# Kernel tuning notes

Measured on AMD Instinct MI355X. Metric: run time of the kernel, lower is better.

## Reference

```python
"""Hybrid streaming-encoder trunk: DEPTH layers, each a single adaLN-conditioned,
pre-RMSNormed mixer sub-layer. Two parallel token-mixer branches (short gated
causal convolution, differential attention with QK-norm + rotary under a
block-causal chunk mask) read the same normalised input. Each branch has a
Mamba-style SiLU gate path and is projected to D_MODEL. The branches are merged
by per-channel sigmoid gates computed from the input, followed by one output
projection and an adaLN-gated residual add.

Inputs:  x (BATCH, SEQ, D_MODEL) float32, c (BATCH, D_MODEL) float32,
         per-layer parameters stacked on a leading DEPTH axis.
Output:  (BATCH, SEQ, D_MODEL)
"""
import math
import jax, jax.numpy as jnp
from jax import lax

D_MODEL = 2048
BATCH = 1
SEQ = 8192
DEPTH = 4

CHUNK = 64
Q_BLOCK = 128
D_CONV = 1024
CONV_WIDTH = 3
N_HEADS = 8
HEAD_DIM = 64
V_DIM = 2 * HEAD_DIM
D_ATTN = N_HEADS * V_DIM
ROPE_THETA = 10000.0
EPS = 1e-6
LAMBDA_STD = 0.1
D_IN = 4 * D_CONV + 4 * D_ATTN + 2 * D_MODEL


def rms_norm(x, g):
    xf = x.astype(jnp.float32)
    y = xf * lax.rsqrt(jnp.mean(xf * xf, axis=-1, keepdims=True) + EPS)
    return (y * g.astype(jnp.float32)).astype(x.dtype)


def split_columns(p, sizes):
    outs, start = [], 0
    for s in sizes:
        outs.append(p[..., start:start + s])
        start += s
    return outs


def rope(x, pos):
    half = HEAD_DIM // 2
    inv = ROPE_THETA ** (-jnp.arange(half, dtype=jnp.float32) / half)
    ang = pos.astype(jnp.float32)[:, None] * inv[None, :]
    cos = jnp.cos(ang)[None, :, None, None, :]
    sin = jnp.sin(ang)[None, :, None, None, :]
    xf = x.astype(jnp.float32)
    x1, x2 = xf[..., :half], xf[..., half:]
    out = jnp.concatenate([x1 * cos - x2 * sin, x2 * cos + x1 * sin], axis=-1)
    return out.astype(x.dtype)


def short_conv_branch(u, b_gate, c_gate, z, conv_w, w_out):
    v = c_gate * u
    y = lax.conv_general_dilated(
        v, conv_w[:, None, :], window_strides=(1,),
        padding=((CONV_WIDTH - 1, 0),),
        dimension_numbers=("NWC", "WIO", "NWC"),
        feature_group_count=D_CONV)
    return (b_gate * y * jax.nn.silu(z)) @ w_out


def diff_attention(q, k, v, lam, lambda_init, subln_g):
    bsz, seq = q.shape[0], q.shape[1]
    scale = HEAD_DIM ** -0.5
    k_chunk = jnp.arange(seq) // CHUNK

    def block(i):
        start = i * Q_BLOCK
        qb = lax.dynamic_slice_in_dim(q, start, Q_BLOCK, axis=1)
        s = jnp.einsum("bqhcd,bkhcd->bhcqk", qb, k,
                       preferred_element_type=jnp.float32) * scale
        q_chunk = (start + jnp.arange(Q_BLOCK)) // CHUNK
        mask = k_chunk[None, :] <= q_chunk[:, None]
        s = jnp.where(mask, s, -jnp.inf)
        p = jax.nn.softmax(s, axis=-1)
        a = p[:, :, 0] - lam * p[:, :, 1]
        return jnp.einsum("bhqk,bkhe->bqhe", a.astype(v.dtype), v)

    out = lax.map(block, jnp.arange(seq // Q_BLOCK))
    out = jnp.moveaxis(out, 0, 1).reshape(bsz, seq, N_HEADS, V_DIM)
    out = rms_norm(out, subln_g) * (1.0 - lambda_init)
    return out.reshape(bsz, seq, D_ATTN)


def setup_inputs(seed: int = 0) -> dict:
    key = jax.random.key(seed)
    ks = jax.random.split(key, 18)
    f32 = jnp.float32
    n = lambda k, shape, s: jax.random.normal(k, shape, f32) * s
    return {
        "x": n(ks[0], (BATCH, SEQ, D_MODEL), 1.0),
        "c": n(ks[1], (BATCH, D_MODEL), 1.0),
        "ada_w": n(ks[2], (DEPTH, D_MODEL, 3 * D_MODEL), D_MODEL ** -0.5),
        "ada_b": n(ks[3], (DEPTH, 3 * D_MODEL), 0.01),
        "norm_g": 1.0 + n(ks[4], (DEPTH, D_MODEL), 0.01),
        "w_in": n(ks[5], (DEPTH, D_MODEL, D_IN), D_MODEL ** -0.5),
        "conv_w": n(ks[6], (DEPTH, CONV_WIDTH, D_CONV), CONV_WIDTH ** -0.5),
        "w_conv_out": n(ks[7], (DEPTH, D_CONV, D_MODEL), D_CONV ** -0.5),
        "q_norm_g": 1.0 + n(ks[8], (DEPTH, HEAD_DIM), 0.01),
        "k_norm_g": 1.0 + n(ks[9], (DEPTH, HEAD_DIM), 0.01),
        "lam_q1": n(ks[10], (DEPTH, HEAD_DIM), LAMBDA_STD),
        "lam_k1": n(ks[11], (DEPTH, HEAD_DIM), LAMBDA_STD),
        "lam_q2": n(ks[12], (DEPTH, HEAD_DIM), LAMBDA_STD),
        "lam_k2": n(ks[13], (DEPTH, HEAD_DIM), LAMBDA_STD),
        "subln_g": 1.0 + n(ks[14], (DEPTH, V_DIM), 0.01),
        "w_attn_out": n(ks[15], (DEPTH, D_ATTN, D_MODEL), D_ATTN ** -0.5),
        "w_o": n(ks[16], (DEPTH, D_MODEL, D_MODEL), D_MODEL ** -0.5),
    }


def reference(x, c, ada_w, ada_b, norm_g, w_in, conv_w, w_conv_out, q_norm_g, k_norm_g,
              lam_q1, lam_k1, lam_q2, lam_k2, subln_g, w_attn_out, w_o):
    bsz, seq = x.shape[0], x.shape[1]
    pos = jnp.arange(seq)
    c_act = jax.nn.silu(c)
    sizes = [D_CONV] * 4 + [D_ATTN] * 4 + [D_MODEL] * 2
    for l in range(DEPTH):
        mod = c_act @ ada_w[l] + ada_b[l]
        shift, scale, gate = jnp.split(mod, 3, axis=-1)
        h = rms_norm(x, norm_g[l]) * (1.0 + scale[:, None, :]) + shift[:, None, :]

        proj = h @ w_in[l]
        u, bg, cg, za, q, k, v, zb, ga, gb = split_columns(proj, sizes)

        y_conv = short_conv_branch(u, bg, cg, za, conv_w[l], w_conv_out[l])

        q = rope(rms_norm(q.reshape(bsz, seq, N_HEADS, 2, HEAD_DIM), q_norm_g[l]), pos)
        k = rope(rms_norm(k.reshape(bsz, seq, N_HEADS, 2, HEAD_DIM), k_norm_g[l]), pos)
        v = v.reshape(bsz, seq, N_HEADS, V_DIM)
        lambda_init = 0.8 - 0.6 * math.exp(-0.3 * l)
        lam = (jnp.exp(jnp.sum(lam_q1[l].astype(jnp.float32) * lam_k1[l].astype(jnp.float32)))
               - jnp.exp(jnp.sum(lam_q2[l].astype(jnp.float32) * lam_k2[l].astype(jnp.float32)))
               + lambda_init)
        o_attn = diff_attention(q, k, v, lam, lambda_init, subln_g[l])
        y_attn = (o_attn * jax.nn.silu(zb)) @ w_attn_out[l]

        merged = jax.nn.sigmoid(ga) * y_conv + jax.nn.sigmoid(gb) * y_attn
        x = x + gate[:, None, :] * (merged @ w_o[l])
    return x
```

## Files before the change

kernel.hip:

```cpp
#include <hip/hip_runtime.h>
#include <hip/hip_cooperative_groups.h>
#include <cstdio>
#include <cstdint>
namespace cg = cooperative_groups;
#ifndef MK_MULTI
#define MK_MULTI 0
#endif
namespace pg8 {
#define PG8_LAS __attribute__((address_space(3)))
typedef unsigned short bf16_t;
typedef short bf16x8 __attribute__((ext_vector_type(8)));
typedef float f32x4 __attribute__((ext_vector_type(4)));
typedef unsigned u32x4 __attribute__((ext_vector_type(4)));
constexpr int BM = 256, BK = 64, HALF = 128, HTB = HALF * BK * 2  , STAGE_BYTES = 8 * HTB, NXCD = 8, WGM = 8;

__host__ __device__ __forceinline__ int lds_byte(int r, int c) { const int st = (r >> 4) * 2 + (c >> 5), rr = r & 15, cc = c & 31, ob = rr * 64 + cc * 2; return st * 1024 + (ob ^ (((ob >> 9) & 1) << 5)); }
__host__ __device__ __forceinline__ void stage_rc(int b, int& R, int& C) { const int st = b / 1024, sb = b % 1024, swz = sb ^ (((sb >> 9) & 1) << 5); R = (st >> 1) * 16 + swz / 64; C = (st & 1) * 32 + (swz % 64) / 2; }
__host__ __device__ __forceinline__ int perm32(int rho) { const int n = rho >> 4, i = rho & 15; return 8 * (i >> 2) + 4 * n + (i & 3); }

struct Unit { int pm, pn; };
struct Gemm { const bf16_t* A; const bf16_t* Bt; int M, N, K; };

struct StaticOrder {
    int nM, nN, nwg, G, c;
    __host__ __device__ void init(int M, int N, int G_, int c_) { nM = M / BM; nN = N / BM; nwg = nM * nN; G = G_; c = c_; }
    __host__ __device__ bool next(int i, Unit& u) const {
        const long L = (long)i * G + c; if (L >= nwg) return false;
        int wgid = (int)L; { const int q = nwg / NXCD, r = nwg % NXCD, xcd = wgid % NXCD, off = wgid / NXCD; wgid = (xcd < r ? xcd * (q + 1) : r * (q + 1) + (xcd - r) * q) + off; }
        const int nig = WGM * nN, gid = wgid / nig, fm = gid * WGM, gsz = (nM - fm) < WGM ? (nM - fm) : WGM;
        u.pm = fm + ((wgid % nig) % gsz); u.pn = (wgid % nig) / gsz; return true;
    }
    __device__ __forceinline__ void a_ready(const Unit&) const {}
    __device__ __forceinline__ void done(const Unit&) const {}
};

__device__ __forceinline__ unsigned cvt_pk_bf16(float lo, float hi) { unsigned r; asm volatile("v_cvt_pk_bf16_f32 %0, %1, %2" : "=v"(r) : "v"(lo), "v"(hi)); return r; }
__device__ __forceinline__ float bf_lo(unsigned w) { return __uint_as_float(w << 16); }
__device__ __forceinline__ float bf_hi(unsigned w) { return __uint_as_float(w & 0xffff0000u); }
__device__ __forceinline__ float fexp2(float x) { return __builtin_amdgcn_exp2f(x); }
__device__ __forceinline__ float frcp(float x) { return __builtin_amdgcn_rcpf(x); }
constexpr float L2E = 1.4426950408889634f;
__device__ __forceinline__ float silu_f(float x) { return x * frcp(1.0f + fexp2(-x * L2E)); }
__device__ __forceinline__ u32x4 pack8(const f32x4 a, const f32x4 b) { u32x4 w; w.x = cvt_pk_bf16(a[0], a[1]); w.y = cvt_pk_bf16(a[2], a[3]); w.z = cvt_pk_bf16(b[0], b[1]); w.w = cvt_pk_bf16(b[2], b[3]); return w; }

struct InProjEpi {
    static constexpr bool PERM = true, AFTER_DRAIN = false;
    bf16_t *Q, *Kb, *V, *VG, *GG, *ZB, *R, *SB; const float* qg; const float* kg; const float* rope; float qscale;
    __device__ __forceinline__ void operator()(const f32x4 (&acc)[2][2][4][2], const Unit& u, int wr, int wc, int fr, int fq) const {
        const int pn = u.pn; const int row0 = u.pm * BM + wr * 64 + fr;
        if (pn < 16) {
            const bool bz = pn >= 8; const int jt = pn & 7; bf16_t* out = bz ? GG : VG; const int col = jt * 128 + wc * 32 + 8 * fq;
#pragma unroll
            for (int ai = 0; ai < 2; ++ai)
#pragma unroll
                for (int m = 0; m < 4; ++m) { const int row = row0 + ai * HALF + m * 16;
                    f32x4 a0 = acc[ai][0][m][0], a1 = acc[ai][0][m][1], b0 = acc[ai][1][m][0], b1 = acc[ai][1][m][1];
                    if (bz) {
#pragma unroll
                        for (int j = 0; j < 4; ++j) { b0[j] = silu_f(b0[j]); b1[j] = silu_f(b1[j]); } }
                    *(u32x4*)(out + (size_t)row * 1024 + col) = pack8(a0 * b0, a1 * b1); }
        } else if (pn < 24) {
            const bool isk = pn >= 20; const int jt = (pn - 16) & 3; const float* gw = isk ? kg : qg; bf16_t* out = isk ? Kb : Q;
            const int d0 = 8 * fq; const int colbase = 64 * (4 * jt + wc) + d0; const float sc = isk ? 1.0f : qscale;
            const f32x4 gl0 = *(const f32x4*)(gw + d0), gl1 = *(const f32x4*)(gw + d0 + 4), gh0 = *(const f32x4*)(gw + 32 + d0), gh1 = *(const f32x4*)(gw + 32 + d0 + 4);
#pragma unroll
            for (int ai = 0; ai < 2; ++ai)
#pragma unroll
                for (int m = 0; m < 4; ++m) { const int row = row0 + ai * HALF + m * 16;
                    const f32x4 xl0 = acc[ai][0][m][0], xl1 = acc[ai][0][m][1], xh0 = acc[ai][1][m][0], xh1 = acc[ai][1][m][1];
                    float ss = 0.f;
#pragma unroll
                    for (int j = 0; j < 4; ++j) ss += xl0[j] * xl0[j] + xl1[j] * xl1[j] + xh0[j] * xh0[j] + xh1[j] * xh1[j];
                    ss += __shfl_xor(ss, 16); ss += __shfl_xor(ss, 32);
                    const float rn = __builtin_amdgcn_rsqf(ss * (1.0f / 64.0f) + 1e-6f);
                    const f32x4* rp = (const f32x4*)(rope + ((size_t)row * 32 + d0) * 2);
                    const f32x4 c0 = rp[0], c1 = rp[1], c2 = rp[2], c3 = rp[3];
                    const f32x4 al0 = xl0 * rn * gl0, al1 = xl1 * rn * gl1, ah0 = xh0 * rn * gh0, ah1 = xh1 * rn * gh1;
                    f32x4 ol0, ol1, oh0, oh1;
                    ol0[0] = al0[0] * c0[0] - ah0[0] * c0[1]; oh0[0] = ah0[0] * c0[0] + al0[0] * c0[1];
                    ol0[1] = al0[1] * c0[2] - ah0[1] * c0[3]; oh0[1] = ah0[1] * c0[2] + al0[1] * c0[3];
                    ol0[2] = al0[2] * c1[0] - ah0[2] * c1[1]; oh0[2] = ah0[2] * c1[0] + al0[2] * c1[1];
                    ol0[3] = al0[3] * c1[2] - ah0[3] * c1[3]; oh0[3] = ah0[3] * c1[2] + al0[3] * c1[3];
                    ol1[0] = al1[0] * c2[0] - ah1[0] * c2[1]; oh1[0] = ah1[0] * c2[0] + al1[0] * c2[1];
                    ol1[1] = al1[1] * c2[2] - ah1[1] * c2[3]; oh1[1] = ah1[1] * c2[2] + al1[1] * c2[3];
                    ol1[2] = al1[2] * c3[0] - ah1[2] * c3[1]; oh1[2] = ah1[2] * c3[0] + al1[2] * c3[1];
                    ol1[3] = al1[3] * c3[2] - ah1[3] * c3[3]; oh1[3] = ah1[3] * c3[2] + al1[3] * c3[3];
                    *(u32x4*)(out + (size_t)row * 1024 + colbase) = pack8(ol0 * sc, ol1 * sc);
                    *(u32x4*)(out + (size_t)row * 1024 + colbase + 32) = pack8(oh0 * sc, oh1 * sc); }
        } else if (pn < 32) {
            const bool zb = pn >= 28; const int jt = (pn - 24) & 3; bf16_t* out = zb ? ZB : V; const int col = jt * 256 + wc * 32 + 8 * fq;
#pragma unroll
            for (int ai = 0; ai < 2; ++ai)
#pragma unroll
                for (int m = 0; m < 4; ++m) { const int row = row0 + ai * HALF + m * 16;
#pragma unroll
                    for (int bj = 0; bj < 2; ++bj) { f32x4 a0 = acc[ai][bj][m][0], a1 = acc[ai][bj][m][1];
                        if (zb) {
#pragma unroll
                            for (int j = 0; j < 4; ++j) { a0[j] = silu_f(a0[j]); a1[j] = silu_f(a1[j]); } }
                        *(u32x4*)(out + (size_t)row * 1024 + col + bj * HALF) = pack8(a0, a1); } }
        } else {
            const int jt = pn - 32; const int col = jt * 128 + wc * 32 + 8 * fq;
#pragma unroll
            for (int ai = 0; ai < 2; ++ai)
#pragma unroll
                for (int m = 0; m < 4; ++m) { const int row = row0 + ai * HALF + m * 16;
                    f32x4 r0, r1, s0, s1;
#pragma unroll
                    for (int n = 0; n < 2; ++n)
#pragma unroll
                        for (int j = 0; j < 4; ++j) { const float a = acc[ai][0][m][n][j], b = acc[ai][1][m][n][j];
                            const float ea = fexp2(-a * L2E), eb = fexp2(-b * L2E); const float sb = frcp(1.0f + eb), r = frcp(1.0f + ea);
                            if (n == 0) { r0[j] = r; s0[j] = sb; } else { r1[j] = r; s1[j] = sb; } }
                    *(u32x4*)(R + (size_t)row * 2048 + col) = pack8(r0, r1);
                    *(u32x4*)(SB + (size_t)row * 2048 + col) = pack8(s0, s1); }
        }
    }
};
struct Merge1Epi {
    static constexpr bool PERM = true, AFTER_DRAIN = false;
    const bf16_t* SA; float* T;
    __device__ __forceinline__ void operator()(const f32x4 (&acc)[2][2][4][2], const Unit& u, int wr, int wc, int fr, int fq) const {
        const int row0 = u.pm * BM + wr * 64 + fr, col0 = u.pn * BM + wc * 32 + 8 * fq;
#pragma unroll
        for (int ai = 0; ai < 2; ++ai)
#pragma unroll
            for (int m = 0; m < 4; ++m) {
#pragma unroll
                for (int bj = 0; bj < 2; ++bj) { const size_t off = (size_t)(row0 + ai * HALF + m * 16) * 2048 + col0 + bj * HALF; const u32x4 w = *(const u32x4*)(SA + off);
                    *(f32x4*)(T + off) = acc[ai][bj][m][0] * (f32x4){bf_lo(w.x), bf_hi(w.x), bf_lo(w.y), bf_hi(w.y)}; *(f32x4*)(T + off + 4) = acc[ai][bj][m][1] * (f32x4){bf_lo(w.z), bf_hi(w.z), bf_lo(w.w), bf_hi(w.w)}; }
                if (m & 1) asm volatile("" ::: "memory"); }
    }
};
struct Merge2Epi {
    static constexpr bool PERM = true, AFTER_DRAIN = false;
    const bf16_t* SB; const float* T; bf16_t* O;
    __device__ __forceinline__ void operator()(const f32x4 (&acc)[2][2][4][2], const Unit& u, int wr, int wc, int fr, int fq) const {
        const int row0 = u.pm * BM + wr * 64 + fr, col0 = u.pn * BM + wc * 32 + 8 * fq;
#pragma unroll
        for (int ai = 0; ai < 2; ++ai)
#pragma unroll
            for (int m = 0; m < 4; ++m) {
#pragma unroll
                for (int bj = 0; bj < 2; ++bj) { const size_t off = (size_t)(row0 + ai * HALF + m * 16) * 2048 + col0 + bj * HALF; const u32x4 w = *(const u32x4*)(SB + off);
                    const f32x4 t0 = *(const f32x4*)(T + off), t1 = *(const f32x4*)(T + off + 4);
                    const f32x4 a0 = t0 + acc[ai][bj][m][0] * (f32x4){bf_lo(w.x), bf_hi(w.x), bf_lo(w.y), bf_hi(w.y)}, a1 = t1 + acc[ai][bj][m][1] * (f32x4){bf_lo(w.z), bf_hi(w.z), bf_lo(w.w), bf_hi(w.w)};
                    *(u32x4*)(O + off) = pack8(a0, a1); }
                if (m & 1) asm volatile("" ::: "memory"); }
    }
};
struct ResEpi {
    static constexpr bool PERM = false, AFTER_DRAIN = false;
    const float* xin; float* xout; const float* gate;
    __device__ __forceinline__ void operator()(const f32x4 (&acc)[2][2][4][2], const Unit& u, int wr, int wc, int fr, int fq) const {
        const int row0 = u.pm * BM + wr * 64 + fr, col0 = u.pn * BM + wc * 32 + 4 * fq;
        f32x4 gv[2][2];
#pragma unroll
        for (int bj = 0; bj < 2; ++bj)
#pragma unroll
            for (int n = 0; n < 2; ++n) gv[bj][n] = *(const f32x4*)(gate + col0 + bj * HALF + n * 16);
#pragma unroll
        for (int ai = 0; ai < 2; ++ai)
#pragma unroll
            for (int m = 0; m < 4; ++m) { const size_t off = (size_t)(row0 + ai * HALF + m * 16) * 2048 + col0;
#pragma unroll
                for (int bj = 0; bj < 2; ++bj)
#pragma unroll
                    for (int n = 0; n < 2; ++n) { const f32x4 xi = *(const f32x4*)(xin + off + bj * HALF + n * 16);
                        *(f32x4*)(xout + off + bj * HALF + n * 16) = xi + gv[bj][n] * acc[ai][bj][m][n]; } }
    }
};
template <class Epi, class Sched, bool ALIGN_EPI = false, bool SP2 = false>
__device__ __forceinline__ void gemm_phase(PG8_LAS unsigned char* lds, const Gemm g, const Sched& S, const Epi& E) {
    int tid_ = threadIdx.x; asm volatile("" : "+v"(tid_));
    const int tid = tid_, wid = __builtin_amdgcn_readfirstlane(tid >> 6), lane = tid & 63, wr = wid >> 2, wc = wid & 3, fr = lane & 15, fq = lane >> 4;
    const int K = g.K, nt = K / BK;
    unsigned voffA[2], voffB[2];
#pragma unroll
    for (int i = 0; i < 2; ++i) { int R, C; stage_rc(tid * 16 + i * 8192, R, C); const int Rb = Epi::PERM ? ((R & ~31) + perm32(R & 31)) : R;
        voffA[i] = (unsigned)(R * K + C) * 2u; voffB[i] = (unsigned)(Rb * K + C) * 2u; }
    const size_t kstep = (size_t)(BK * 2);
    const size_t hstep = (size_t)HALF * K * 2;
    const size_t tstep = 2 * hstep;
    const unsigned ldsw = (unsigned)wid * 1024u;
    const int aoff = lds_byte(wr * 64 + fr, fq * 8), boff = lds_byte(wc * 32 + fr, fq * 8);
#define PG8_SA(b, h) (((b) * 2 + (h)) * HTB)
#define PG8_SB(b, h) ((4 + (b) * 2 + (h)) * HTB)
#define PG8_STAGE(bufoff, gbase, voff) do { _Pragma("unroll") for (int _i = 0; _i < 2; ++_i) \
        __builtin_amdgcn_global_load_lds((const unsigned*)((const char*)(gbase) + (voff)[_i]), (PG8_LAS unsigned*)(lds + (bufoff) + ldsw + _i * 8192), 16, 0, 0); } while (0)
#define PG8_LDA(dst, b, h) do { _Pragma("unroll") for (int m = 0; m < 4; ++m) _Pragma("unroll") for (int k = 0; k < 2; ++k) dst[m][k] = *(const PG8_LAS bf16x8*)(lds + PG8_SA(b, h) + aoff + m * 2048 + k * 1024); } while (0)
#define PG8_LDB(dst, b, h) do { _Pragma("unroll") for (int n = 0; n < 2; ++n) _Pragma("unroll") for (int k = 0; k < 2; ++k) dst[n][k] = *(const PG8_LAS bf16x8*)(lds + PG8_SB(b, h) + boff + n * 2048 + k * 1024); } while (0)
#define PG8_MMA(ai, bj, At, Bt) do { __builtin_amdgcn_s_setprio(1); _Pragma("unroll") for (int m = 0; m < 4; ++m) _Pragma("unroll") for (int n = 0; n < 2; ++n) _Pragma("unroll") for (int k = 0; k < 2; ++k) \
        acc[ai][bj][m][n] = __builtin_amdgcn_mfma_f32_16x16x32_bf16(Bt[n][k], At[m][k], acc[ai][bj][m][n], 0, 0, 0); __builtin_amdgcn_s_setprio(0); } while (0)
#define PG8_WAIT_V(n) asm volatile("s_waitcnt vmcnt(" #n ")" ::: "memory")
#define PG8_WAIT_L(n) asm volatile("s_waitcnt lgkmcnt(" #n ")" ::: "memory")
#define PG8_BAR __builtin_amdgcn_s_barrier()
#define PG8_SCHED __builtin_amdgcn_sched_barrier(0)
    Unit cur, nxt; int ui = 0;
    if (!S.next(0, cur)) return;
    f32x4 acc[2][2][4][2];
#pragma unroll
    for (int a = 0; a < 2; ++a)
#pragma unroll
        for (int b = 0; b < 2; ++b)
#pragma unroll
            for (int m = 0; m < 4; ++m)
#pragma unroll
                for (int n = 0; n < 2; ++n) acc[a][b][m][n] = (f32x4){0.f, 0.f, 0.f, 0.f};
    bf16x8 At[4][2], B0[2][2], B1[2][2];
    const char* cA = (const char*)g.A + (size_t)cur.pm * tstep; const char* cB = (const char*)g.Bt + (size_t)cur.pn * tstep;
    S.a_ready(cur);
    if constexpr (SP2) {
        PG8_STAGE(PG8_SB(0, 0), cB, voffB); PG8_STAGE(PG8_SB(0, 1), cB + hstep, voffB); PG8_STAGE(PG8_SA(0, 0), cA, voffA); PG8_STAGE(PG8_SA(0, 1), cA + hstep, voffA);
        if (wr == 1) PG8_BAR;
        PG8_WAIT_V(2); PG8_BAR;
        PG8_STAGE(PG8_SB(1, 0), cB + kstep, voffB); PG8_STAGE(PG8_SA(1, 0), cA + kstep, voffA); PG8_STAGE(PG8_SB(1, 1), cB + hstep + kstep, voffB);
        PG8_WAIT_V(6); PG8_BAR;
    } else {
        PG8_STAGE(PG8_SB(0, 0), cB, voffB); PG8_STAGE(PG8_SA(0, 0), cA, voffA); PG8_STAGE(PG8_SB(0, 1), cB + hstep, voffB); PG8_STAGE(PG8_SA(0, 1), cA + hstep, voffA);
        if (wr == 1) PG8_BAR;
        PG8_WAIT_V(4); PG8_BAR;
        PG8_STAGE(PG8_SB(1, 0), cB + kstep, voffB); PG8_STAGE(PG8_SA(1, 0), cA + kstep, voffA); PG8_STAGE(PG8_SB(1, 1), cB + hstep + kstep, voffB);
        PG8_WAIT_V(6); PG8_BAR;
    }
    for (;;) {
        const bool has_next = S.next(ui + 1, nxt);
        const char* nA = has_next ? (const char*)g.A + (size_t)nxt.pm * tstep : cA; const char* nB = has_next ? (const char*)g.Bt + (size_t)nxt.pn * tstep : cB;
        for (int t = 0; t < nt; t += 2) {
            const bool last = (t == nt - 2);
            const char* a1 = cA + (size_t)(t + 1) * kstep;
            const char* a2 = last ? nA : cA + (size_t)(t + 2) * kstep; const char* b2 = last ? nB : cB + (size_t)(t + 2) * kstep;
            const char* a3 = a2 + kstep; const char* b3 = b2 + kstep;
            if (last && has_next) S.a_ready(nxt);
            if constexpr (SP2) {
            PG8_LDB(B0, 0, 0); PG8_LDB(B1, 0, 1); PG8_SCHED; PG8_LDA(At, 0, 0); PG8_STAGE(PG8_SA(1, 1), a1 + hstep, voffA);
            PG8_WAIT_V(8); PG8_WAIT_L(0); PG8_BAR; PG8_MMA(0, 0, At, B0); PG8_MMA(0, 1, At, B1); PG8_BAR; PG8_SCHED;
            PG8_LDA(At, 0, 1); PG8_STAGE(PG8_SB(0, 0), b2, voffB); PG8_STAGE(PG8_SB(0, 1), b2 + hstep, voffB); PG8_STAGE(PG8_SA(0, 0), a2, voffA);
            PG8_WAIT_V(8); PG8_WAIT_L(0); PG8_BAR; PG8_MMA(1, 0, At, B0); PG8_MMA(1, 1, At, B1); PG8_BAR; PG8_SCHED;
            PG8_LDB(B0, 1, 0); PG8_LDB(B1, 1, 1); PG8_SCHED; PG8_LDA(At, 1, 0); PG8_STAGE(PG8_SA(0, 1), a2 + hstep, voffA);
            PG8_WAIT_V(8); PG8_WAIT_L(0); PG8_BAR; PG8_MMA(0, 0, At, B0); PG8_MMA(0, 1, At, B1); PG8_BAR; PG8_SCHED;
            PG8_LDA(At, 1, 1); PG8_STAGE(PG8_SB(1, 0), b3, voffB); PG8_STAGE(PG8_SB(1, 1), b3 + hstep, voffB); PG8_STAGE(PG8_SA(1, 0), a3, voffA);
            PG8_WAIT_V(8); PG8_WAIT_L(0); PG8_BAR; PG8_MMA(1, 0, At, B0); PG8_MMA(1, 1, At, B1); PG8_BAR; PG8_SCHED;
            } else {
            PG8_LDB(B0, 0, 0); PG8_SCHED; PG8_LDA(At, 0, 0); PG8_STAGE(PG8_SA(1, 1), a1 + hstep, voffA);
            PG8_WAIT_L(8); PG8_BAR; PG8_WAIT_L(0); PG8_MMA(0, 0, At, B0); PG8_BAR; PG8_SCHED;
            PG8_LDB(B1, 0, 1); PG8_STAGE(PG8_SB(0, 0), b2, voffB);
            PG8_BAR; PG8_WAIT_L(0); PG8_MMA(0, 1, At, B1); PG8_BAR;
            PG8_LDA(At, 0, 1); PG8_STAGE(PG8_SA(0, 0), a2, voffA);
            PG8_BAR; PG8_WAIT_L(0); PG8_MMA(1, 0, At, B0); PG8_BAR; PG8_SCHED;
            PG8_STAGE(PG8_SB(0, 1), b2 + hstep, voffB);
            PG8_WAIT_V(6); PG8_BAR; PG8_MMA(1, 1, At, B1); PG8_BAR;
            PG8_LDB(B0, 1, 0); PG8_SCHED; PG8_LDA(At, 1, 0); PG8_STAGE(PG8_SA(0, 1), a2 + hstep, voffA);
            PG8_WAIT_L(8); PG8_BAR; PG8_WAIT_L(0); PG8_MMA(0, 0, At, B0); PG8_BAR; PG8_SCHED;
            PG8_LDB(B1, 1, 1); PG8_STAGE(PG8_SB(1, 0), b3, voffB);
            PG8_BAR; PG8_WAIT_L(0); PG8_MMA(0, 1, At, B1); PG8_BAR;
            PG8_LDA(At, 1, 1); PG8_STAGE(PG8_SA(1, 0), a3, voffA);
            PG8_BAR; PG8_WAIT_L(0); PG8_MMA(1, 0, At, B0); PG8_BAR; PG8_SCHED;
            PG8_STAGE(PG8_SB(1, 1), b3 + hstep, voffB);
            PG8_WAIT_V(6); PG8_BAR; PG8_MMA(1, 1, At, B1); PG8_BAR;
            }
        }
        if constexpr (ALIGN_EPI) { if (wr == 0) PG8_BAR; }
        if constexpr (!Epi::AFTER_DRAIN) { E(acc, cur, wr, wc, fr, fq); S.done(cur); }
        if (!has_next) break;
#pragma unroll
        for (int a = 0; a < 2; ++a)
#pragma unroll
            for (int b = 0; b < 2; ++b)
#pragma unroll
                for (int m = 0; m < 4; ++m)
#pragma unroll
                    for (int n = 0; n < 2; ++n) acc[a][b][m][n] = (f32x4){0.f, 0.f, 0.f, 0.f};
        cur = nxt; cA = nA; cB = nB; ++ui;
        if constexpr (ALIGN_EPI) { if (wr == 1) PG8_BAR; }
    }
    PG8_WAIT_V(0);
    if constexpr (!ALIGN_EPI) { if (wr == 0) PG8_BAR; }
    PG8_BAR;
    if constexpr (Epi::AFTER_DRAIN) { E.fused(acc, cur, wr, wc, fr, fq, lds, wid, lane); S.done(cur); }
#undef PG8_SA
#undef PG8_SB
#undef PG8_STAGE
#undef PG8_LDA
#undef PG8_LDB
#undef PG8_MMA
#undef PG8_WAIT_V
#undef PG8_WAIT_L
#undef PG8_BAR
#undef PG8_SCHED
}
}
constexpr int S_ = 8192, D_ = 2048, DIN = 12288, DEPTH = 4;
constexpr size_t MiB = 1u << 20;
constexpr size_t WS_MOD = 0, WS_ROPE = 1 * MiB, WS_WIN = 4 * MiB, WS_WOUT = 196 * MiB, WS_WO = 228 * MiB, WS_H = 260 * MiB, WS_Q = 292 * MiB, WS_K = 308 * MiB, WS_V = 324 * MiB,
                 WS_VG = 340 * MiB, WS_GG = 356 * MiB, WS_ZB = 372 * MiB, WS_R = 388 * MiB, WS_SB = 420 * MiB, WS_YCAT = 452 * MiB, WS_MG = 484 * MiB, WS_X = 516 * MiB, WS_T = 580 * MiB, WS_END = 644 * MiB;
constexpr int LDS_BYTES = 147456;
#define LAS __attribute__((address_space(3)))
typedef unsigned short bf16;
typedef unsigned v4u __attribute__((ext_vector_type(4)));
typedef unsigned v2u __attribute__((ext_vector_type(2)));
typedef float f32x4 __attribute__((ext_vector_type(4)));
typedef float f32x16 __attribute__((ext_vector_type(16)));
typedef short bf16x8 __attribute__((ext_vector_type(8)));
typedef short s16x4 __attribute__((ext_vector_type(4)));
using pg8::cvt_pk_bf16; using pg8::bf_lo; using pg8::bf_hi; using pg8::fexp2; using pg8::frcp; using pg8::L2E;

struct Args { const float* in[17]; float* out; unsigned char* ws; int ph_lo, ph_hi; };

__device__ __forceinline__ float wave_sum(float v) {
#pragma unroll
    for (int o = 1; o < 64; o <<= 1) v += __shfl_xor(v, o);
    return v;
}
__device__ __forceinline__ int map_in(int n0) {
    if (n0 < 4096) { const int seg = n0 >> 10, ch = n0 & 1023; const int tile = ((seg & 1) ? 8 : 0) + (ch >> 7); return tile * 256 + ((seg >> 1) ? 128 : 0) + (ch & 127); }
    if (n0 < 6144) { const int isk = n0 >= 5120, e = n0 - (isk ? 5120 : 4096), g = e >> 6, d = e & 63; return (16 + 4 * isk + (g >> 2)) * 256 + 128 * (d >> 5) + 32 * (g & 3) + (d & 31); }
    if (n0 < 8192) return n0;
    { const int isb = n0 >= 10240, j = n0 - (isb ? 10240 : 8192); return (32 + (j >> 7)) * 256 + 128 * isb + (j & 127); }
}
__device__ __forceinline__ void transpose_item(const float* W, int N, bf16* WT, int ldd, int koff, int k0, int n0, int drow0, LAS float* scr, int lane) {
#pragma unroll 8
    for (int i = 0; i < 32; ++i) { const int kk = 2 * i + (lane >> 5); scr[kk * 33 + (lane & 31)] = W[(size_t)(k0 + kk) * N + n0 + (lane & 31)]; }
    asm volatile("s_waitcnt lgkmcnt(0)" ::: "memory");
    const int c = lane & 7;
#pragma unroll
    for (int j = 0; j < 4; ++j) { const int n = (lane >> 3) + 8 * j; const LAS float* s = scr + (8 * c) * 33 + n;
        v4u o; o.x = cvt_pk_bf16(s[0 * 33], s[1 * 33]); o.y = cvt_pk_bf16(s[2 * 33], s[3 * 33]); o.z = cvt_pk_bf16(s[4 * 33], s[5 * 33]); o.w = cvt_pk_bf16(s[6 * 33], s[7 * 33]);
        *(v4u*)(WT + (size_t)(drow0 + n) * ldd + koff + k0 + 8 * c) = o; }
    asm volatile("s_waitcnt lgkmcnt(0)" ::: "memory");
}
__device__ __forceinline__ void prologue(const Args& a, LAS unsigned char* lds, int tid, int lane, int wave) {
    unsigned char* ws = a.ws;
    if (blockIdx.x < 192 || gridDim.x < 192) {
        LAS float* cact = (LAS float*)lds; LAS float* red = (LAS float*)(lds + 8192);
        for (int i = tid; i < D_; i += 512) { const float v = a.in[1][i]; cact[i] = pg8::silu_f(v); }
        __syncthreads();
        for (int cgi = blockIdx.x; cgi < 192; cgi += gridDim.x) {
            const int l = cgi / 48, col0 = (cgi % 48) * 128 + 2 * lane;
            const float* w = a.in[2] + (size_t)l * D_ * 6144 + col0; float s0 = 0.f, s1 = 0.f;
#pragma unroll 8
            for (int k = wave * 256; k < wave * 256 + 256; ++k) { const float2 v = *(const float2*)(w + (size_t)k * 6144); const float cv = cact[k]; s0 += cv * v.x; s1 += cv * v.y; }
            red[wave * 128 + 2 * lane] = s0; red[wave * 128 + 2 * lane + 1] = s1;
            __syncthreads();
            if (tid < 128) { float s = a.in[3][l * 6144 + (cgi % 48) * 128 + tid];
#pragma unroll
                for (int w8 = 0; w8 < 8; ++w8) s += red[w8 * 128 + tid];
                ((float*)(ws + WS_MOD))[l * 6144 + (cgi % 48) * 128 + tid] = s; }
            __syncthreads();
        }
    }
    for (int e = blockIdx.x * 512 + tid; e < S_ * 32; e += gridDim.x * 512) {
        const int pos = e >> 5, i = e & 31; const float inv = exp2f(-(float)i * (13.287712379549449f / 32.0f)); const float ang = (float)pos * inv;
        const double rev = (double)ang * 0.15915494309189535; const float fr = (float)(rev - floor(rev));
        ((float2*)(ws + WS_ROPE))[e] = make_float2(__builtin_amdgcn_cosf(fr), __builtin_amdgcn_sinf(fr));
    }
    LAS float* scr = (LAS float*)(lds + wave * 16384);
    const int gw = blockIdx.x * 8 + wave, NGW = gridDim.x * 8;
    constexpr int I_IN = 32 * 384, I_C = 16 * 64, I_A = 16 * 64, I_O = 32 * 64, I_L = I_IN + I_C + I_A + I_O;
    for (int it = gw; it < DEPTH * I_L; it += NGW) {
        const int l = it / I_L; int r = it % I_L;
        if (r < I_IN) { const int kb = r / 384, nb = r % 384; transpose_item(a.in[5] + (size_t)l * D_ * DIN, DIN, (bf16*)(ws + WS_WIN) + (size_t)l * DIN * D_, D_, 0, 64 * kb, 32 * nb, map_in(32 * nb), scr, lane); continue; } r -= I_IN;
        if (r < I_C) { const int kb = r / 64, nb = r % 64; transpose_item(a.in[7] + (size_t)l * 1024 * D_, D_, (bf16*)(ws + WS_WOUT) + (size_t)l * D_ * D_, 1024, 0, 64 * kb, 32 * nb, 32 * nb, scr, lane); continue; } r -= I_C;
        if (r < I_A) { const int kb = r / 64, nb = r % 64; transpose_item(a.in[15] + (size_t)l * 1024 * D_, D_, (bf16*)(ws + WS_WOUT) + (size_t)l * D_ * D_ + (size_t)D_ * 1024, 1024, 0, 64 * kb, 32 * nb, 32 * nb, scr, lane); continue; } r -= I_A;
        { const int kb = r / 64, nb = r % 64; transpose_item(a.in[16] + (size_t)l * D_ * D_, D_, (bf16*)(ws + WS_WO) + (size_t)l * D_ * D_, D_, 0, 64 * kb, 32 * nb, 32 * nb, scr, lane); }
    }
}
__device__ __forceinline__ void norm_phase(const float* x, const float* g, const float* mod, bf16* H, int lane, int wave) {
    const int gw = blockIdx.x * 8 + wave, NGW = gridDim.x * 8;
    for (int row = gw; row < S_; row += NGW) {
        const f32x4* xr = (const f32x4*)(x + (size_t)row * D_) + lane; f32x4 v[8]; float s = 0.f;
#pragma unroll
        for (int j = 0; j < 8; ++j) { v[j] = xr[64 * j]; s += (v[j].x * v[j].x + v[j].y * v[j].y) + (v[j].z * v[j].z + v[j].w * v[j].w); }
        const float rinv = __builtin_amdgcn_rsqf(wave_sum(s) * (1.0f / D_) + 1e-6f);
        v2u* o8 = (v2u*)(H + (size_t)row * D_) + lane;
#pragma unroll
        for (int j = 0; j < 8; ++j) { const int col = 4 * lane + 256 * j; const f32x4 gg = *(const f32x4*)(g + col), sh = *(const f32x4*)(mod + col), sc = *(const f32x4*)(mod + 2048 + col);
            const f32x4 y = v[j] * rinv * gg * (sc + 1.0f) + sh; v2u w; w.x = cvt_pk_bf16(y.x, y.y); w.y = cvt_pk_bf16(y.z, y.w); o8[64 * j] = w; }
    }
}
__device__ __forceinline__ void conv_phase(const bf16* VG, const bf16* GG, const float* cw, bf16* YCAT, int tid) {
    for (int item = blockIdx.x * 512 + tid; item < 1024 * 128; item += gridDim.x * 512) {
        const int cgp = item & 127, rg = item >> 7, ch = cgp * 8, t0 = rg * 8;
        float w0[8], w1[8], w2[8], v0[8], v1[8];
#pragma unroll
        for (int j = 0; j < 8; ++j) { w0[j] = cw[ch + j]; w1[j] = cw[1024 + ch + j]; w2[j] = cw[2048 + ch + j]; v0[j] = 0.f; v1[j] = 0.f; }
        if (t0 > 0) { const v4u a = *(const v4u*)(VG + (size_t)(t0 - 2) * 1024 + ch), b = *(const v4u*)(VG + (size_t)(t0 - 1) * 1024 + ch);
            v0[0] = bf_lo(a.x); v0[1] = bf_hi(a.x); v0[2] = bf_lo(a.y); v0[3] = bf_hi(a.y); v0[4] = bf_lo(a.z); v0[5] = bf_hi(a.z); v0[6] = bf_lo(a.w); v0[7] = bf_hi(a.w);
            v1[0] = bf_lo(b.x); v1[1] = bf_hi(b.x); v1[2] = bf_lo(b.y); v1[3] = bf_hi(b.y); v1[4] = bf_lo(b.z); v1[5] = bf_hi(b.z); v1[6] = bf_lo(b.w); v1[7] = bf_hi(b.w); }
#pragma unroll
        for (int i = 0; i < 8; ++i) { const v4u a = *(const v4u*)(VG + (size_t)(t0 + i) * 1024 + ch), gq = *(const v4u*)(GG + (size_t)(t0 + i) * 1024 + ch);
            float v2[8], gv[8], y[8];
            v2[0] = bf_lo(a.x); v2[1] = bf_hi(a.x); v2[2] = bf_lo(a.y); v2[3] = bf_hi(a.y); v2[4] = bf_lo(a.z); v2[5] = bf_hi(a.z); v2[6] = bf_lo(a.w); v2[7] = bf_hi(a.w);
            gv[0] = bf_lo(gq.x); gv[1] = bf_hi(gq.x); gv[2] = bf_lo(gq.y); gv[3] = bf_hi(gq.y); gv[4] = bf_lo(gq.z); gv[5] = bf_hi(gq.z); gv[6] = bf_lo(gq.w); gv[7] = bf_hi(gq.w);
#pragma unroll
            for (int j = 0; j < 8; ++j) { y[j] = gv[j] * (w0[j] * v0[j] + w1[j] * v1[j] + w2[j] * v2[j]); v0[j] = v1[j]; v1[j] = v2[j]; }
            v4u o; o.x = cvt_pk_bf16(y[0], y[1]); o.y = cvt_pk_bf16(y[2], y[3]); o.z = cvt_pk_bf16(y[4], y[5]); o.w = cvt_pk_bf16(y[6], y[7]);
            *(v4u*)(YCAT + (size_t)(t0 + i) * 1024 + ch) = o; }
    }
}
namespace att {
constexpr int KS = 144, VS = 320, KT_BYTES = 2 * 64 * KS, VT_BYTES = 64 * VS, BUF = KT_BYTES + VT_BYTES;
constexpr float THR = 8.0f;
__device__ __forceinline__ int crow(int r, int hi) { return (r & 3) + 8 * (r >> 2) + 4 * hi; }
__device__ __forceinline__ s16x4 vtr(const LAS unsigned char* p) { return __builtin_bit_cast(s16x4, __builtin_amdgcn_ds_read_tr16_b64_v4i16((LAS s16x4*)p)); }
__device__ __forceinline__ void unit(LAS unsigned char* lds, const bf16* Q, const bf16* K, const bf16* V, const bf16* ZB, bf16* YCAT, const float* subg, float lam, float oscale, int h, int qb, int tid, int lane, int w) {
    const int c = w >> 2, wq = w & 3, r32 = lane & 31, hi = lane >> 5;
    const int q0 = 128 * qb + 32 * wq, NT = 2 * qb + 2, ntw = (q0 >> 6) + 1;
    bf16x8 qf[4];
    { const bf16* qp = Q + (size_t)(q0 + r32) * 1024 + 128 * h + 64 * c + 8 * hi;
#pragma unroll
      for (int ks = 0; ks < 4; ++ks) qf[ks] = *(const bf16x8*)(qp + 16 * ks); }
    const int key_s = tid >> 4, ch_s = tid & 15;
    const bf16* kg = K + (size_t)key_s * 1024 + 128 * h + ch_s * 8; const bf16* vg = V + (size_t)key_s * 1024 + 128 * h + ch_s * 8;
    const int kdst = (ch_s >> 3) * 64 * KS + key_s * KS + (ch_s & 7) * 16, vdst = KT_BYTES + key_s * VS + ch_s * 16;
    v4u kr[2], vr[2];
#define ATT_LOAD(t) do { _Pragma("unroll") for (int i_ = 0; i_ < 2; ++i_) { kr[i_] = *(const v4u*)(kg + (size_t)(64 * (t) + 32 * i_) * 1024); vr[i_] = *(const v4u*)(vg + (size_t)(64 * (t) + 32 * i_) * 1024); } } while (0)
#define ATT_STORE(b) do { _Pragma("unroll") for (int i_ = 0; i_ < 2; ++i_) { *(LAS v4u*)(lds + (b) * BUF + kdst + 32 * i_ * KS) = kr[i_]; *(LAS v4u*)(lds + (b) * BUF + vdst + 32 * i_ * VS) = vr[i_]; } } while (0)
    ATT_LOAD(0); ATT_STORE(0);
    f32x16 o[4];
#pragma unroll
    for (int b = 0; b < 4; ++b) o[b] = f32x16{};
    float mref = -1e30f, l = 0.f;
    const int kfo = c * 64 * KS + r32 * KS + hi * 16;
    const int vfo = KT_BYTES + (4 * hi + ((lane & 15) >> 2)) * VS + (16 * ((lane >> 4) & 1) + 4 * (lane & 3)) * 2;
    for (int t = 0; t < NT; ++t) {
        __syncthreads();
        if (t + 1 < NT) ATT_LOAD(t + 1);
        if (t < ntw) {
            const LAS unsigned char* kb = lds + (t & 1) * BUF + kfo; const LAS unsigned char* vb = lds + (t & 1) * BUF + vfo;
            f32x16 p0 = f32x16{}, p1 = f32x16{};
#pragma unroll
            for (int ks = 0; ks < 4; ++ks) { const bf16x8 a0 = *(const LAS bf16x8*)(kb + ks * 32), a1 = *(const LAS bf16x8*)(kb + 32 * KS + ks * 32);
                p0 = __builtin_amdgcn_mfma_f32_32x32x16_bf16(a0, qf[ks], p0, 0, 0, 0); p1 = __builtin_amdgcn_mfma_f32_32x32x16_bf16(a1, qf[ks], p1, 0, 0, 0); }
            float rm = fmaxf(p0[0], p1[0]);
#pragma unroll
            for (int r = 1; r < 16; ++r) rm = fmaxf(rm, fmaxf(p0[r], p1[r]));
            rm = fmaxf(rm, __shfl_xor(rm, 32));
            if (__any(rm > mref + THR)) { const float mn = fmaxf(mref, rm); const float al = fexp2(mref - mn); mref = mn; l *= al;
#pragma unroll
                for (int b = 0; b < 4; ++b) o[b] *= al; }
            float ls = 0.f;
#pragma unroll
            for (int r = 0; r < 16; ++r) { p0[r] = fexp2(p0[r] - mref); p1[r] = fexp2(p1[r] - mref); ls += p0[r] + p1[r]; }
            l += ls;
            bf16x8 pw[4];
#pragma unroll
            for (int s = 0; s < 4; ++s) { v4u u_;
                if (s < 2) { u_.x = cvt_pk_bf16(p0[8 * s], p0[8 * s + 1]); u_.y = cvt_pk_bf16(p0[8 * s + 2], p0[8 * s + 3]); u_.z = cvt_pk_bf16(p0[8 * s + 4], p0[8 * s + 5]); u_.w = cvt_pk_bf16(p0[8 * s + 6], p0[8 * s + 7]); }
                else { const int s2 = s - 2; u_.x = cvt_pk_bf16(p1[8 * s2], p1[8 * s2 + 1]); u_.y = cvt_pk_bf16(p1[8 * s2 + 2], p1[8 * s2 + 3]); u_.z = cvt_pk_bf16(p1[8 * s2 + 4], p1[8 * s2 + 5]); u_.w = cvt_pk_bf16(p1[8 * s2 + 6], p1[8 * s2 + 7]); }
                pw[s] = __builtin_bit_cast(bf16x8, u_); }
#pragma unroll
            for (int s = 0; s < 4; ++s)
#pragma unroll
                for (int b = 0; b < 4; ++b) { const s16x4 lo = vtr(vb + s * 16 * VS + b * 64), hh = vtr(vb + s * 16 * VS + 8 * VS + b * 64);
                    const bf16x8 vf = (bf16x8){lo[0], lo[1], lo[2], lo[3], hh[0], hh[1], hh[2], hh[3]};
                    o[b] = __builtin_amdgcn_mfma_f32_32x32x16_bf16(vf, pw[s], o[b], 0, 0, 0); }
        }
        if (t + 1 < NT) ATT_STORE((t + 1) & 1);
    }
#undef ATT_LOAD
#undef ATT_STORE
    __syncthreads();
    l += __shfl_xor(l, 32); const float inv = 1.0f / l;
    LAS float* ex = (LAS float*)lds + wq * 4096;
    if (c == 1) {
#pragma unroll
        for (int b = 0; b < 4; ++b)
#pragma unroll
            for (int r = 0; r < 16; ++r) ex[(32 * b + crow(r, hi)) * 32 + r32] = o[b][r] * inv;
    }
    __syncthreads();
    if (c == 0) {
        float ss = 0.f;
#pragma unroll
        for (int b = 0; b < 4; ++b)
#pragma unroll
            for (int r = 0; r < 16; ++r) { const float v = o[b][r] * inv - lam * ex[(32 * b + crow(r, hi)) * 32 + r32]; o[b][r] = v; ss += v * v; }
        ss += __shfl_xor(ss, 32);
        const float rn = __builtin_amdgcn_rsqf(ss * (1.0f / 128.0f) + 1e-6f) * oscale;
        const int row = q0 + r32;
#pragma unroll
        for (int b = 0; b < 4; ++b)
#pragma unroll
            for (int g = 0; g < 4; ++g) { const int dv = 32 * b + 8 * g + 4 * hi;
                const v2u z = *(const v2u*)(ZB + (size_t)row * 1024 + 128 * h + dv); const f32x4 sg = *(const f32x4*)(subg + dv);
                v2u wv; wv.x = cvt_pk_bf16(o[b][4 * g] * rn * sg.x * bf_lo(z.x), o[b][4 * g + 1] * rn * sg.y * bf_hi(z.x)); wv.y = cvt_pk_bf16(o[b][4 * g + 2] * rn * sg.z * bf_lo(z.y), o[b][4 * g + 3] * rn * sg.w * bf_hi(z.y));
                *(v2u*)(YCAT + (size_t)S_ * 1024 + (size_t)row * 1024 + 128 * h + dv) = wv; }
    }
    __syncthreads();
}
}

__global__ void __launch_bounds__(512, 2) mega_fwd(Args args) {
    extern __shared__ __attribute__((aligned(16))) unsigned char lds_raw[];
    LAS unsigned char* lds = (LAS unsigned char*)lds_raw;
    int tid = threadIdx.x, lane = tid & 63, wave = __builtin_amdgcn_readfirstlane(tid >> 6);
#define RELAUNDER() do { tid = threadIdx.x; asm volatile("" : "+v"(tid)); lane = tid & 63; wave = __builtin_amdgcn_readfirstlane(tid >> 6); } while (0)
    unsigned char* ws = args.ws;
    const int lo = args.ph_lo, hi = args.ph_hi;
#define IN(k) (lo <= (k) && (k) < hi)
#define SEAM(k) do { if (IN(k) && IN((k) + 1)) cg::this_grid().sync(); } while (0)
    if (IN(0)) {
#ifndef NO_PRO
 prologue(args, lds, tid, lane, wave);
#endif
 }
    SEAM(0);
    bf16* Hb = (bf16*)(ws + WS_H); bf16* Qb = (bf16*)(ws + WS_Q); bf16* Kb = (bf16*)(ws + WS_K); bf16* Vb = (bf16*)(ws + WS_V); bf16* VG = (bf16*)(ws + WS_VG); bf16* GG = (bf16*)(ws + WS_GG);
    bf16* ZB = (bf16*)(ws + WS_ZB); bf16* Rb = (bf16*)(ws + WS_R); bf16* SBb = (bf16*)(ws + WS_SB); bf16* YC = (bf16*)(ws + WS_YCAT); bf16* MG = (bf16*)(ws + WS_MG); float* XW = (float*)(ws + WS_X);
    for (int l = 0; l < DEPTH; ++l) {
        const int pb = 1 + 5 * l;
        const float* mod = (const float*)(ws + WS_MOD) + l * 6144;
        const float* xin = (l == 0) ? args.in[0] : XW; float* xout = (l == DEPTH - 1) ? args.out : XW;
#ifndef NO_NORM
        RELAUNDER();
        if (IN(pb)) norm_phase(xin, args.in[4] + l * D_, mod, Hb, lane, wave);
#endif
        SEAM(pb);
        if (IN(pb + 1)) {
            pg8::Gemm g{Hb, (const bf16*)(ws + WS_WIN) + (size_t)l * DIN * D_, S_, DIN, D_}; pg8::StaticOrder S; S.init(S_, DIN, gridDim.x, (int)blockIdx.x);
            pg8::InProjEpi E{Qb, Kb, Vb, VG, GG, ZB, Rb, SBb, args.in[8] + l * 64, args.in[9] + l * 64, (const float*)(ws + WS_ROPE), 0.125f * L2E};
#ifndef NO_INPROJ
            pg8::gemm_phase<pg8::InProjEpi, pg8::StaticOrder, true, true>(lds, g, S, E);
#endif
        }
        SEAM(pb + 1);
        if (IN(pb + 2)) { RELAUNDER();
#ifndef NO_CONV
            conv_phase(VG, GG, args.in[6] + l * 3 * 1024, YC, tid);
#endif
            const float s1 = wave_sum(args.in[10][l * 64 + lane] * args.in[11][l * 64 + lane]), s2 = wave_sum(args.in[12][l * 64 + lane] * args.in[13][l * 64 + lane]);
            const float linit = 0.8f - 0.6f * expf(-0.3f * (float)l); const float lam = expf(s1) - expf(s2) + linit;
#ifndef NO_ATT
            for (int pr = blockIdx.x; pr < 256; pr += gridDim.x) { const int h = pr & 7, pi = pr >> 3;
                att::unit(lds, Qb, Kb, Vb, ZB, YC, args.in[14] + l * 128, lam, 1.0f - linit, h, 63 - pi, tid, lane, wave);
                att::unit(lds, Qb, Kb, Vb, ZB, YC, args.in[14] + l * 128, lam, 1.0f - linit, h, pi, tid, lane, wave); }
#endif
        }
        SEAM(pb + 2);
        if (IN(pb + 3)) {
            pg8::StaticOrder S; S.init(S_, D_, gridDim.x, (int)blockIdx.x); float* Tb = (float*)(ws + WS_T);
#ifndef NO_MERGE
            { pg8::Gemm g{YC, (const bf16*)(ws + WS_WOUT) + (size_t)l * D_ * D_, S_, D_, 1024}; pg8::Merge1Epi E{Rb, Tb};
              pg8::gemm_phase<pg8::Merge1Epi, pg8::StaticOrder, true, true>(lds, g, S, E); }
            { pg8::Gemm g{YC + (size_t)S_ * 1024, (const bf16*)(ws + WS_WOUT) + (size_t)l * D_ * D_ + (size_t)D_ * 1024, S_, D_, 1024}; pg8::Merge2Epi E{SBb, Tb, MG};
              pg8::gemm_phase<pg8::Merge2Epi, pg8::StaticOrder, true, true>(lds, g, S, E); }
#endif
        }
        SEAM(pb + 3);
        if (IN(pb + 4)) {
            pg8::Gemm g{MG, (const bf16*)(ws + WS_WO) + (size_t)l * D_ * D_, S_, D_, D_}; pg8::StaticOrder S; S.init(S_, D_, gridDim.x, (int)blockIdx.x);
            pg8::ResEpi E{xin, xout, mod + 4096};
#ifndef NO_RES
            pg8::gemm_phase<pg8::ResEpi, pg8::StaticOrder, true, true>(lds, g, S, E);
#endif
        }
        SEAM(pb + 4);
    }
#undef IN
#undef SEAM
}
constexpr int N_PHASES = 1 + 5 * DEPTH;

extern "C" void kernel_launch(void* const* d_in, const int* in_sizes, int n_in, void* d_out, int out_size, void* d_ws, size_t ws_size, hipStream_t stream) {
    static int grid = 0;
    if (grid == 0) {
        if (n_in != 17 || out_size != S_ * D_ || ws_size < WS_END) { fprintf(stderr, "kernel_launch: unexpected shapes (n_in %d out %d ws %zu)\n", n_in, out_size, ws_size); grid = -1; return; }
        int dev = 0, cus = 0, per_cu = 0;
        hipGetDevice(&dev); hipDeviceGetAttribute(&cus, hipDeviceAttributeMultiprocessorCount, dev);
        if (hipFuncSetAttribute((const void*)mega_fwd, hipFuncAttributeMaxDynamicSharedMemorySize, LDS_BYTES) != hipSuccess) { fprintf(stderr, "kernel_launch: hipFuncSetAttribute failed\n"); grid = -1; return; }
        if (hipOccupancyMaxActiveBlocksPerMultiprocessor(&per_cu, (const void*)mega_fwd, 512, LDS_BYTES) != hipSuccess || per_cu < 1) { fprintf(stderr, "kernel_launch: occupancy query says %d\n", per_cu); per_cu = 1; }
        (void)hipGetLastError();
        grid = cus * 1;
        if (grid > 256) grid = 256;
    }
    if (grid < 0) return;
    Args a{};
    for (int i = 0; i < 17; ++i) a.in[i] = (const float*)d_in[i];
    a.out = (float*)d_out; a.ws = (unsigned char*)d_ws;
#if MK_MULTI
    for (int p = 0; p < N_PHASES; ++p) { a.ph_lo = p; a.ph_hi = p + 1; hipLaunchKernelGGL(mega_fwd, dim3(grid), dim3(512), LDS_BYTES, stream, a); }
#else
    a.ph_lo = 0; a.ph_hi = N_PHASES;
    void* kargs[] = {&a};
    hipError_t e = hipLaunchCooperativeKernel((const void*)mega_fwd, dim3(grid), dim3(512), kargs, LDS_BYTES, stream);
    if (e != hipSuccess) fprintf(stderr, "cooperative launch failed: %s (grid %d)\n", hipGetErrorString(e), grid);
#endif
}
```

Before: 4.238 ms.

## Replace cooperative grid sync with hierarchical per-XCD atomic barrier

Replaces cg::this_grid().sync() at all phase seams after the prologue with a custom two-level barrier. Blocks first arrive on a per-XCD counter, and one leader per XCD then joins a top-level counter using agent-scope atomics, with sleep-spin and a timeout escape. The aim is to cut global barrier latency across the 20 seams. The control region is zeroed with a memset on every launch, and REP_* repeat loops (default 1) are added as profiling hooks. The timeout escape and the assumption that every block posts before the first barrier add risk to correctness.

```diff
diff --git a/kernel.hip b/kernel.hip
--- a/kernel.hip
+++ b/kernel.hip
@@ -3,6 +3,21 @@
 #include <cstdio>
 #include <cstdint>
 namespace cg = cooperative_groups;
+#ifndef REP_PRO
+#define REP_PRO 1
+#endif
+#ifndef REP_NORM
+#define REP_NORM 1
+#endif
+#ifndef REP_INPROJ
+#define REP_INPROJ 1
+#endif
+#ifndef REP_ATT
+#define REP_ATT 1
+#endif
+#ifndef REP_MERGE
+#define REP_MERGE 1
+#endif
 #ifndef MK_MULTI
 #define MK_MULTI 0
 #endif
@@ -292,6 +307,7 @@
 }
 constexpr int S_ = 8192, D_ = 2048, DIN = 12288, DEPTH = 4;
 constexpr size_t MiB = 1u << 20;
+constexpr size_t WS_CTL = 3 * MiB, CTL_BYTES = 65536;
 constexpr size_t WS_MOD = 0, WS_ROPE = 1 * MiB, WS_WIN = 4 * MiB, WS_WOUT = 196 * MiB, WS_WO = 228 * MiB, WS_H = 260 * MiB, WS_Q = 292 * MiB, WS_K = 308 * MiB, WS_V = 324 * MiB,
                  WS_VG = 340 * MiB, WS_GG = 356 * MiB, WS_ZB = 372 * MiB, WS_R = 388 * MiB, WS_SB = 420 * MiB, WS_YCAT = 452 * MiB, WS_MG = 484 * MiB, WS_X = 516 * MiB, WS_T = 580 * MiB, WS_END = 644 * MiB;
 constexpr int LDS_BYTES = 147456;
@@ -491,6 +507,74 @@
 }
 }
 
+#define XB_TMO      128
+#define XB_XCNT(j)  (256  + 64 * (j))
+#define XB_XSUB(j)  (1280 + 64 * (j))
+#define XB_XGEN(j)  (2304 + 64 * (j))
+#define XB_TOP      3328
+#define XB_TOPGEN   3392
+#define XCD_BAR_WORDS 3456
+#define XB_SPIN_CAP (1u << 18)
+
+__device__ __forceinline__ unsigned xb_ld(unsigned* p)              { return __hip_atomic_load(p, __ATOMIC_RELAXED, __HIP_MEMORY_SCOPE_AGENT); }
+__device__ __forceinline__ unsigned xb_add(unsigned* p, unsigned v) { return __hip_atomic_fetch_add(p, v, __ATOMIC_RELAXED, __HIP_MEMORY_SCOPE_AGENT); }
+__device__ __forceinline__ unsigned xb_xcc_id() { return (unsigned)__builtin_amdgcn_s_getreg((3 << 11) | 20) & 0xFu; }
+#define XB_SPIN(cond, bar) do { unsigned _sp = 0; while (cond) { __builtin_amdgcn_s_sleep(1); \
+    if ((++_sp & 255u) == 0u) { if (xb_ld(&(bar)[XB_TMO])) break; if (_sp > XB_SPIN_CAP) { atomicAdd(&(bar)[XB_TMO], 1u); break; } } } } while (0)
+
+struct XcdBarrier {
+    unsigned* bar; unsigned x;
+    volatile LAS unsigned* st;
+};
+
+__device__ __forceinline__ XcdBarrier xcd_barrier_post(unsigned* bar, volatile LAS unsigned* st) {
+    XcdBarrier b; b.bar = bar; b.x = xb_xcc_id(); b.st = st;
+    if (threadIdx.x == 0) (void)xb_add(&bar[XB_XCNT(b.x)], 1u);
+    return b;
+}
+__device__ __forceinline__ void xcd_barrier_complete(unsigned* bar, unsigned x, unsigned& nloc, unsigned& nx) {
+    const unsigned G = gridDim.x * gridDim.y * gridDim.z;
+    unsigned sum, cnt, mine, sp = 0u;
+    for (;;) {
+        sum = 0u; cnt = 0u; mine = 0u;
+#pragma unroll
+        for (unsigned j = 0; j < 16; ++j) { const unsigned c = xb_ld(&bar[XB_XCNT(j)]); sum += c; cnt += (c > 0u) ? 1u : 0u; mine = (j == x) ? c : mine; }
+        if (sum == G) break;
+        __builtin_amdgcn_s_sleep(1);
+        if ((++sp & 255u) == 0u) { if (xb_ld(&bar[XB_TMO])) break; if (sp > XB_SPIN_CAP) { atomicAdd(&bar[XB_TMO], 1u); break; } }
+    }
+    nloc = mine > 0u ? mine : 1u; nx = cnt > 0u ? cnt : 1u;
+}
+
+__device__ __forceinline__ void xcd_barrier(const XcdBarrier& b) {
+    asm volatile("s_waitcnt vmcnt(0)" ::: "memory");
+    __syncthreads();
+    if (threadIdx.x == 0) {
+        unsigned* bar = b.bar;
+        __builtin_amdgcn_s_waitcnt(0);
+        unsigned nloc = b.st[0], nx = b.st[1];
+        if (nloc == 0u) { xcd_barrier_complete(bar, b.x, nloc, nx); b.st[0] = nloc; b.st[1] = nx; }
+        const unsigned old = xb_add(&bar[XB_XSUB(b.x)], 1u);
+        const unsigned gen = old / nloc;
+        if (old + 1u == (gen + 1u) * nloc) {
+            __builtin_amdgcn_fence(__ATOMIC_RELEASE, "agent");
+            asm volatile("s_waitcnt vmcnt(0)" ::: "memory");
+            const unsigned og = xb_add(&bar[XB_TOP], 1u);
+            const unsigned tg = og / nx;
+            if (og + 1u == (tg + 1u) * nx) xb_add(&bar[XB_TOPGEN], 1u);
+            else XB_SPIN(xb_ld(&bar[XB_TOPGEN]) == tg, bar);
+            __builtin_amdgcn_fence(__ATOMIC_ACQUIRE, "agent");
+            xb_add(&bar[XB_XGEN(b.x)], 1u);
+            asm volatile("s_waitcnt vmcnt(0)" ::: "memory");
+        } else {
+            XB_SPIN(xb_ld(&bar[XB_XGEN(b.x)]) == gen, bar);
+            __builtin_amdgcn_fence(__ATOMIC_ACQUIRE, "agent");
+            asm volatile("s_waitcnt vmcnt(0)" ::: "memory");
+        }
+    }
+    __syncthreads();
+}
+
 __global__ void __launch_bounds__(512, 2) mega_fwd(Args args) {
     extern __shared__ __attribute__((aligned(16))) unsigned char lds_raw[];
     LAS unsigned char* lds = (LAS unsigned char*)lds_raw;
@@ -498,11 +582,15 @@
 #define RELAUNDER() do { tid = threadIdx.x; asm volatile("" : "+v"(tid)); lane = tid & 63; wave = __builtin_amdgcn_readfirstlane(tid >> 6); } while (0)
     unsigned char* ws = args.ws;
     const int lo = args.ph_lo, hi = args.ph_hi;
+    volatile LAS unsigned* bst = (volatile LAS unsigned*)(lds + 131072 + 32);
+    if (tid < 2) bst[tid] = 0u;
+    __syncthreads();
+    XcdBarrier bar = xcd_barrier_post((unsigned*)(ws + WS_CTL), bst);
 #define IN(k) (lo <= (k) && (k) < hi)
-#define SEAM(k) do { if (IN(k) && IN((k) + 1)) cg::this_grid().sync(); } while (0)
+#define SEAM(k) do { if (IN(k) && IN((k) + 1)) { if ((k) == 0) cg::this_grid().sync(); else xcd_barrier(bar); } } while (0)
     if (IN(0)) {
 #ifndef NO_PRO
- prologue(args, lds, tid, lane, wave);
+ for (int rep_ = 0; rep_ < REP_PRO; ++rep_) { prologue(args, lds, tid, lane, wave); __syncthreads(); }
 #endif
  }
     SEAM(0);
@@ -514,14 +602,14 @@
         const float* xin = (l == 0) ? args.in[0] : XW; float* xout = (l == DEPTH - 1) ? args.out : XW;
 #ifndef NO_NORM
         RELAUNDER();
-        if (IN(pb)) norm_phase(xin, args.in[4] + l * D_, mod, Hb, lane, wave);
+        if (IN(pb)) for (int rep_ = 0; rep_ < REP_NORM; ++rep_) norm_phase(xin, args.in[4] + l * D_, mod, Hb, lane, wave);
 #endif
         SEAM(pb);
         if (IN(pb + 1)) {
             pg8::Gemm g{Hb, (const bf16*)(ws + WS_WIN) + (size_t)l * DIN * D_, S_, DIN, D_}; pg8::StaticOrder S; S.init(S_, DIN, gridDim.x, (int)blockIdx.x);
             pg8::InProjEpi E{Qb, Kb, Vb, VG, GG, ZB, Rb, SBb, args.in[8] + l * 64, args.in[9] + l * 64, (const float*)(ws + WS_ROPE), 0.125f * L2E};
 #ifndef NO_INPROJ
-            pg8::gemm_phase<pg8::InProjEpi, pg8::StaticOrder, true, true>(lds, g, S, E);
+            for (int rep_ = 0; rep_ < REP_INPROJ; ++rep_) pg8::gemm_phase<pg8::InProjEpi, pg8::StaticOrder, true, true>(lds, g, S, E);
 #endif
         }
         SEAM(pb + 1);
@@ -532,6 +620,7 @@
             const float s1 = wave_sum(args.in[10][l * 64 + lane] * args.in[11][l * 64 + lane]), s2 = wave_sum(args.in[12][l * 64 + lane] * args.in[13][l * 64 + lane]);
             const float linit = 0.8f - 0.6f * expf(-0.3f * (float)l); const float lam = expf(s1) - expf(s2) + linit;
 #ifndef NO_ATT
+            for (int rep_ = 0; rep_ < REP_ATT; ++rep_)
             for (int pr = blockIdx.x; pr < 256; pr += gridDim.x) { const int h = pr & 7, pi = pr >> 3;
                 att::unit(lds, Qb, Kb, Vb, ZB, YC, args.in[14] + l * 128, lam, 1.0f - linit, h, 63 - pi, tid, lane, wave);
                 att::unit(lds, Qb, Kb, Vb, ZB, YC, args.in[14] + l * 128, lam, 1.0f - linit, h, pi, tid, lane, wave); }
@@ -541,10 +630,12 @@
         if (IN(pb + 3)) {
             pg8::StaticOrder S; S.init(S_, D_, gridDim.x, (int)blockIdx.x); float* Tb = (float*)(ws + WS_T);
 #ifndef NO_MERGE
+            for (int rep_ = 0; rep_ < REP_MERGE; ++rep_) {
             { pg8::Gemm g{YC, (const bf16*)(ws + WS_WOUT) + (size_t)l * D_ * D_, S_, D_, 1024}; pg8::Merge1Epi E{Rb, Tb};
               pg8::gemm_phase<pg8::Merge1Epi, pg8::StaticOrder, true, true>(lds, g, S, E); }
             { pg8::Gemm g{YC + (size_t)S_ * 1024, (const bf16*)(ws + WS_WOUT) + (size_t)l * D_ * D_ + (size_t)D_ * 1024, S_, D_, 1024}; pg8::Merge2Epi E{SBb, Tb, MG};
               pg8::gemm_phase<pg8::Merge2Epi, pg8::StaticOrder, true, true>(lds, g, S, E); }
+            }
 #endif
         }
         SEAM(pb + 3);
@@ -575,6 +666,7 @@
         if (grid > 256) grid = 256;
     }
     if (grid < 0) return;
+    if (hipMemsetAsync((char*)d_ws + WS_CTL, 0, CTL_BYTES, stream) != hipSuccess) { fprintf(stderr, "kernel_launch: memset failed\n"); return; }
     Args a{};
     for (int i = 0; i < 17; ++i) a.in[i] = (const float*)d_in[i];
     a.out = (float*)d_out; a.ws = (unsigned char*)d_ws;
```

After: 3.880 ms. 8.4% less time.
